# Performance work log

Hardware: AMD Instinct MI355X
Metric: run time of the kernel (lower is better)

Reference implementation:

```python
import jax, jax.numpy as jnp
from jax import lax
import numpy as np

D_MODEL = 2048
BATCH = 2
SEQ = 4096
DEPTH = 4
DEC_BATCH = 8
DEC_SEQ = 8
PAST_LEN = 16384

N_EVEN = (DEPTH + 1) // 2
N_ODD = DEPTH // 2
EPS = 1e-6
NEG_BIG = -1e30

H_A = 8
DH_A = 128
W_A = H_A * DH_A
DILATED_GROUPS = ((128, 1), (512, 4), (2048, 16))
WINDOW_MAX = 2048
ATTN_BLOCK = 128

W_B = 1024
H_B = 8
BH_B = W_B // H_B
CONV_B = 4
LRU_C = 8.0

H_C = 8
DK_C = 128
DV_C = 128
KEY_C = H_C * DK_C
W_C = H_C * DV_C

H_D = 4
DK_D = 128
DV_D = 256
KEY_D = H_D * DK_D
W_D = H_D * DV_D
GATE_RANK = 16
GLA_TAU = 16.0
CHUNK = 64

D_FF = 5504
CONV_F = 3

IN_AB = 3 * W_A + 2 * W_B
MIX_AB = W_A + W_B
IN_CD = 2 * KEY_C + 2 * W_C + 2 * KEY_D + 2 * W_D + GATE_RANK
MIX_CD = W_C + W_D


F32 = jnp.float32


def rmsnorm(x, g):
    xf = x.astype(F32)
    y = xf * lax.rsqrt(jnp.mean(xf * xf, axis=-1, keepdims=True) + EPS)
    return (y * g.astype(F32)).astype(x.dtype)


def split_cols(z, sizes):
    idx = np.cumsum(sizes)[:-1].tolist()
    return jnp.split(z, idx, axis=-1)


def causal_dwconv(x, buf, w, b):
    width = w.shape[0]
    T = x.shape[1]
    xp = jnp.concatenate([buf.astype(x.dtype), x], axis=1)
    y = b
    for j in range(width):
        y = y + w[j] * xp[:, j:j + T]
    return y, xp[:, xp.shape[1] - (width - 1):]


def dilated_attn_prompt(q, k, v, window, dilation):
    Bb, S, H, Dh = q.shape
    n = window // dilation
    QB = ATTN_BLOCK
    span = dilation * QB
    Sp = -(-S // span) * span
    NB = Sp // span

    def split(t):
        t = jnp.pad(t, ((0, 0), (0, Sp - S), (0, 0), (0, 0)))
        t = t.reshape(Bb, NB, QB, dilation, H, Dh)
        return jnp.transpose(t, (0, 3, 1, 2, 4, 5))

    def with_prev(t):
        prev = jnp.pad(t, ((0, 0), (0, 0), (1, 0), (0, 0), (0, 0), (0, 0)))[:, :, :-1]
        return jnp.concatenate([prev, t], axis=3)

    qb = split(q)
    kb = with_prev(split(k))
    vb = with_prev(split(v))
    s = jnp.einsum('brnihd,brnjhd->brnhij', qb, kb).astype(F32) * (Dh ** -0.5)
    nb = jnp.arange(NB)[:, None, None]
    ii = jnp.arange(QB)[None, :, None]
    jj = jnp.arange(2 * QB)[None, None, :]
    rel = ii - jj + QB
    valid = (rel >= 0) & (rel <= n) & (nb * QB + jj - QB >= 0)
    s = jnp.where(valid[None, None, :, None], s, NEG_BIG)
    m = jnp.max(s, axis=-1, keepdims=True)
    pr = jnp.where(valid[None, None, :, None], jnp.exp(s - m), 0.0)
    den = jnp.sum(pr, axis=-1)
    o = jnp.einsum('brnhij,brnjhd->brnihd', pr, vb.astype(F32)) / jnp.swapaxes(den, 3, 4)[..., None]
    lse = jnp.swapaxes(m[..., 0] + jnp.log(den), 3, 4)
    o = jnp.transpose(o, (0, 2, 3, 1, 4, 5)).reshape(Bb, Sp, H, Dh)[:, :S]
    lse = jnp.transpose(lse, (0, 2, 3, 1, 4)).reshape(Bb, Sp, H)[:, :S]
    return o, lse


def dilated_attn_step(q, kc, vc, window, dilation, L):
    T = q.shape[1]
    Dh = q.shape[-1]
    n = window // dilation
    idx = L + jnp.arange(T)[:, None] - dilation * jnp.arange(n + 1)[None, :]
    valid = idx >= 0
    idx = jnp.maximum(idx, 0)
    kg = jnp.take(kc, idx, axis=1)
    vg = jnp.take(vc, idx, axis=1)
    s = jnp.einsum('bthd,btjhd->bthj', q, kg).astype(F32) * (Dh ** -0.5)
    s = jnp.where(valid[None, :, None, :], s, NEG_BIG)
    m = jnp.max(s, axis=-1, keepdims=True)
    pr = jnp.where(valid[None, :, None, :], jnp.exp(s - m), 0.0)
    den = jnp.sum(pr, axis=-1)
    o = jnp.einsum('bthj,btjhd->bthd', pr, vg.astype(F32)) / den[..., None]
    return o, m[..., 0] + jnp.log(den)


def combine_dilations(res):
    outs = jnp.stack([o for o, _ in res])
    w = jax.nn.softmax(jnp.stack([l for _, l in res]), axis=0)
    return jnp.sum(w[..., None] * outs, axis=0)


def _lin_combine(left, right):
    a_l, u_l = left
    a_r, u_r = right
    return a_l * a_r, a_r * u_l + u_r


def rg_lru(x, h0, wa, ba, wx, bx, lam):
    Bb, T, _ = x.shape
    xf = x.astype(F32)
    xh = xf.reshape(Bb, T, H_B, BH_B)
    r = jax.nn.sigmoid(jnp.einsum('bthi,hij->bthj', xh, wa.astype(F32)).reshape(Bb, T, W_B) + ba)
    ig = jax.nn.sigmoid(jnp.einsum('bthi,hij->bthj', xh, wx.astype(F32)).reshape(Bb, T, W_B) + bx)
    log_a = -LRU_C * r * jax.nn.softplus(-lam.astype(F32))
    a = jnp.exp(log_a)
    u = jnp.sqrt(-jnp.expm1(2.0 * log_a)) * (ig * xf)
    u = u.at[:, 0].add(a[:, 0] * h0.astype(F32))
    _, h = lax.associative_scan(_lin_combine, (a, u), axis=1)
    return h, h[:, -1]


def chunk_gla(q, k, v, lg, s0):
    Bb, T, H, K = q.shape
    V = v.shape[-1]
    c = min(CHUNK, T)
    Tp = -(-T // c) * c

    def to_chunks(t):
        t = jnp.pad(t.astype(F32), ((0, 0), (0, Tp - T), (0, 0), (0, 0)))
        return jnp.moveaxis(t.reshape(Bb, Tp // c, c, H, t.shape[-1]), 1, 0)

    tri = jnp.tril(jnp.ones((c, c), bool))[None, :, :, None, None]

    def step(S, inp):
        qc, kc, vc, gc = inp
        b = jnp.cumsum(gc, axis=1)
        o_inter = jnp.einsum('bthk,bhkv->bthv', qc * jnp.exp(b), S)
        diff = b[:, :, None] - b[:, None, :]
        decay = jnp.where(tri, jnp.exp(jnp.where(tri, diff, 0.0)), 0.0)
        A = jnp.einsum('bthk,bshk,btshk->bhts', qc, kc, decay)
        o_intra = jnp.einsum('bhts,bshv->bthv', A, vc)
        b_last = b[:, -1]
        kdec = kc * jnp.exp(b_last[:, None] - b)
        S_new = jnp.exp(b_last)[..., None] * S + jnp.einsum('bshk,bshv->bhkv', kdec, vc)
        return S_new, o_inter + o_intra

    s_T, o = lax.scan(step, s0.astype(F32), (to_chunks(q), to_chunks(k), to_chunks(v), to_chunks(lg)))
    o = jnp.moveaxis(o, 0, 1).reshape(Bb, Tp, H, V)[:, :T]
    return o, s_T


def mix_ab(hn, p, i, kv_buf, conv_buf, h0):
    Bb, T, _ = hn.shape
    q, k, v, xb, gb = split_cols(hn @ p['w_in_ab'][i], (W_A, W_A, W_A, W_B, W_B))
    q = rmsnorm(q.reshape(Bb, T, H_A, DH_A), p['q_norm'][i])
    k = rmsnorm(k.reshape(Bb, T, H_A, DH_A), p['k_norm'][i])
    v = v.reshape(Bb, T, H_A, DH_A)
    if kv_buf is None:
        res = [dilated_attn_prompt(q, k, v, w, d) for (w, d) in DILATED_GROUPS]
        new_kv = jnp.stack([k, v], axis=2)[:, T - min(WINDOW_MAX, T):]
    else:
        L = kv_buf.shape[1]
        kc = jnp.concatenate([kv_buf[:, :, 0].astype(k.dtype), k], axis=1)
        vc = jnp.concatenate([kv_buf[:, :, 1].astype(v.dtype), v], axis=1)
        res = [dilated_attn_step(q, kc, vc, w, d, L) for (w, d) in DILATED_GROUPS]
        new_kv = jnp.stack([k, v], axis=2)
    o_a = combine_dilations(res).reshape(Bb, T, W_A)
    xc, new_conv = causal_dwconv(xb, conv_buf, p['lru_conv_w'][i], p['lru_conv_b'][i])
    hs, h_last = rg_lru(xc, h0, p['lru_wa'][i], p['lru_ba'][i], p['lru_wx'][i], p['lru_bx'][i], p['lru_lambda'][i])
    o_b = hs * jax.nn.gelu(gb.astype(F32))
    y = jnp.concatenate([o_a, o_b], axis=-1).astype(hn.dtype) @ p['w_out_ab'][i]
    return y, new_kv, new_conv, h_last


def mix_cd(hn, p, i, lb, s_c0, s_d0):
    Bb, T, _ = hn.shape
    qc, fc, ic, gc, qd, kd, vd, rd, ad = split_cols(
        hn @ p['w_in_cd'][i], (KEY_C, KEY_C, W_C, W_C, KEY_D, KEY_D, W_D, W_D, GATE_RANK))
    zf = fc.astype(F32).reshape(Bb, T, H_C, DK_C)
    lbh = lb.reshape(H_C, DK_C)
    log_f = jnp.log(lbh + (1.0 - lbh) * jax.nn.sigmoid(zf))
    k_c = (1.0 - lbh) * jax.nn.sigmoid(-zf)
    o_c, s_c = chunk_gla(qc.reshape(Bb, T, H_C, DK_C), k_c, ic.reshape(Bb, T, H_C, DV_C), log_f, s_c0)
    o_c = rmsnorm(o_c, p['hgrn_norm'][i]) * jax.nn.silu(gc.astype(F32).reshape(Bb, T, H_C, DV_C))
    z_a = ad.astype(F32) @ p['gla_wg2'][i].astype(F32) + p['gla_bg'][i]
    log_alpha = (jax.nn.log_sigmoid(z_a) / GLA_TAU).reshape(Bb, T, H_D, DK_D)
    o_d, s_d = chunk_gla(qd.reshape(Bb, T, H_D, DK_D) * (DK_D ** -0.5), kd.reshape(Bb, T, H_D, DK_D),
                         vd.reshape(Bb, T, H_D, DV_D), log_alpha, s_d0)
    o_d = rmsnorm(o_d, p['gla_norm'][i]) * jax.nn.silu(rd.astype(F32).reshape(Bb, T, H_D, DV_D))
    y = jnp.concatenate([o_c.reshape(Bb, T, W_C), o_d.reshape(Bb, T, W_D)], axis=-1).astype(hn.dtype) @ p['w_out_cd'][i]
    return y, s_c, s_d


def conv_ffn(hn, p, layer, buf):
    g, u = split_cols(hn @ p['ffn_w_up'][layer], (D_FF, D_FF))
    gc, new_buf = causal_dwconv(g, buf, p['ffn_conv_w'][layer], p['ffn_conv_b'][layer])
    return (jax.nn.silu(gc) * u) @ p['ffn_w_down'][layer], new_buf


def run_trunk(x, p, st):
    Bb = x.shape[0]
    dt = x.dtype
    pr = jax.nn.softmax(p['hgrn_lb_logits'].astype(F32), axis=0)
    lower_bounds = jnp.cumsum(pr, axis=0) - pr[0]
    kvs, convs, hs, shg, sgl, ffs = [], [], [], [], [], []
    for layer in range(DEPTH):
        i = layer // 2
        hn = rmsnorm(x, p['norm_mix'][layer])
        if layer % 2 == 0:
            if st is None:
                kv_buf = None
                conv_buf = jnp.zeros((Bb, CONV_B - 1, W_B), dt)
                h0 = jnp.zeros((Bb, W_B), F32)
            else:
                kv_buf, conv_buf, h0 = st[0][i], st[1][i], st[2][i]
            y, n_kv, n_conv, n_h = mix_ab(hn, p, i, kv_buf, conv_buf, h0)
            kvs.append(n_kv)
            convs.append(n_conv)
            hs.append(n_h)
        else:
            if st is None:
                s_c0 = jnp.zeros((Bb, H_C, DK_C, DV_C), F32)
                s_d0 = jnp.zeros((Bb, H_D, DK_D, DV_D), F32)
            else:
                s_c0, s_d0 = st[3][i], st[4][i]
            y, n_c, n_d = mix_cd(hn, p, i, lower_bounds[i], s_c0, s_d0)
            shg.append(n_c)
# ... rest of the reference not shown
```

## Files before the change

### kernel.hip

```cpp
#include <hip/hip_runtime.h>
namespace mk {
#define MK_LAS __attribute__((address_space(3)))
#define MK_GAS __attribute__((address_space(1)))
typedef unsigned short bf16_t;
typedef short bf16x8 __attribute__((ext_vector_type(8)));
typedef short s16x4 __attribute__((ext_vector_type(4)));
typedef float f32x4 __attribute__((ext_vector_type(4)));
typedef float f32x2 __attribute__((ext_vector_type(2)));
typedef unsigned u32x4 __attribute__((ext_vector_type(4)));
typedef unsigned u32x2 __attribute__((ext_vector_type(2)));

constexpr int D = 2048, NB = 2, SEQ = 4096, MP = NB * SEQ, SB = 8, ST = 8, MS = SB * ST, MT = MP + MS;
constexpr int HA = 8, DH = 128, WA = 1024, WB = 1024, HB_ = 8, LA = 2048;
constexpr int N_AB = 5120, N_CD = 7680, N_CD_SRC = 7184, N_CDZ = 7168, FF = 5504, N_UP = 2 * FF;
constexpr int HC = 8, HD_ = 4, DK = 128, DVC = 128, DVD = 256;
constexpr float EPS = 1e-6f;
constexpr int NCHUNK = SEQ / 64;
constexpr int ZC_QC = 0, ZC_KC = 1024, ZC_IC = 2048, ZC_GC = 3072, ZC_QD = 4096, ZC_KD = 4608, ZC_VD = 5120, ZC_RD = 6144;

constexpr size_t MiB = 1u << 20;
constexpr size_t WS_CTL = 0, CTL_BYTES = 1 * MiB;
constexpr size_t WS_WINAB = 1 * MiB, SZ_WINAB = (size_t)N_AB * D * 2;
constexpr size_t WS_WOUTAB = WS_WINAB + 2 * SZ_WINAB, SZ_WOUT = (size_t)D * D * 2;
constexpr size_t WS_WINCD = WS_WOUTAB + 2 * SZ_WOUT, SZ_WINCD = (size_t)N_CD * D * 2;
// ... 541 lines not shown
}
__device__ __forceinline__ void sample_plain(Frame& F, const bf16_t* Wt, const float* rss, int N, int nwg_main, float* dst, int ldd, bool up_map) {
    MK_LAS float* red = (MK_LAS float*)F.lds; int s0, sstep; sample_units_range(F, nwg_main, N / 128, s0, sstep);
    const bf16_t* A = (const bf16_t*)(F.ws + WS_XB16) + (size_t)MP * D;
    for (int su = s0; su < N / 128; su += sstep) {
        sgemm_tile<8>(red, A, Wt, D, 128 * su, F.wave, F.lane);
        const int row = F.tid >> 3, part = F.tid & 7; const float rs = fast_rsq(rss_s(rss, row) * (1.0f / D) + EPS);
        const int col = up_map ? ((su & 1) * FF + (su >> 1) * 128) : 128 * su;
        float* o = dst + (size_t)row * ldd + col + 16 * part;
#pragma unroll
        for (int j = 0; j < 16; ++j) o[j] = sred4<8>(red, row, 16 * part + j) * rs;
        __syncthreads();
    }
}
__device__ __forceinline__ void sample_res(Frame& F, const bf16_t* A, const bf16_t* Wt, int K, float* yout, float* rss_next) {
    MK_LAS float* red = (MK_LAS float*)F.lds; int s0, sstep; sample_units_range(F, 256, D / 16, s0, sstep);
    bf16_t* xb = (bf16_t*)(F.ws + WS_XB16) + (size_t)MP * D;
    for (int su = s0; su < D / 16; su += sstep) {
        sgemm_tile<1>(red, A, Wt, K, 16 * su, F.wave, F.lane);
        const int lane = F.lane; const int row = F.tid >> 3, c2 = 2 * (F.tid & 7); const size_t o = (size_t)row * D + 16 * su + c2;
        const unsigned xo = *(const unsigned*)(xb + o);
        const float v0 = bflo(xo) + sred4<1>(red, row, c2), v1 = bfhi(xo) + sred4<1>(red, row, c2 + 1);
        *(unsigned*)(xb + o) = pk2(v0, v1); if (yout) { yout[o] = v0; yout[o + 1] = v1; }
        float ss = v0 * v0 + v1 * v1; ss += SHX(ss, 1); ss += SHX(ss, 2); ss += SHX(ss, 4);
        if ((F.tid & 7) == 0) rss_next[(size_t)row * 128 + su] = ss;
        __syncthreads();
    }
}

__device__ __forceinline__ void ffn_fixup(Frame& F, int layer) {
    const int gt = F.vcu * 512 + F.tid, NGT = F.G * 512;
    const float* cw = F.in[I_FCW] + (size_t)layer * 3 * FF; const float* cb = F.in[I_FCB] + (size_t)layer * FF;
    const float* ghead = (const float*)(F.ws + WS_GHEAD); const float* gtail = (const float*)(F.ws + WS_GTAIL); bf16_t* HBp = (bf16_t*)(F.ws + WS_Z);
    for (int it = gt; it < 30 * 2 * FF; it += NGT) { const int f = it % FF, r = (it / FF) & 1, ti = it / (2 * FF); const int pm = ti + 1 + (ti >= 15 ? 1 : 0);
        const float g0 = ghead[((size_t)pm * 2 + 0) * (2 * FF) + f], t0 = gtail[((size_t)(pm - 1) * 2 + 0) * FF + f], t1 = gtail[((size_t)(pm - 1) * 2 + 1) * FF + f];
        float gc, uu;
        if (r == 0) { gc = cb[f] + cw[f] * t0 + cw[FF + f] * t1 + cw[2 * FF + f] * g0; uu = ghead[((size_t)pm * 2 + 0) * (2 * FF) + FF + f]; }
        else { const float g1 = ghead[((size_t)pm * 2 + 1) * (2 * FF) + f]; gc = cb[f] + cw[f] * t1 + cw[FF + f] * g0 + cw[2 * FF + f] * g1; uu = ghead[((size_t)pm * 2 + 1) * (2 * FF) + FF + f]; }
        HBp[(size_t)(pm * 256 + r) * FF + f] = (bf16_t)f2bf(silu_f(gc) * uu); }
    const float* gus = (const float*)(F.ws + WS_GUS); const float* sbuf = F.in[I_SFF] + (size_t)layer * SB * 2 * FF;
    for (int it = gt; it < MS * FF; it += NGT) { const int f = it % FF, row = it / FF, t = row & 7, b = row >> 3;
        const float x0 = gus[(size_t)row * N_UP + f];
        const float x1 = (t >= 1) ? gus[(size_t)(row - 1) * N_UP + f] : sbuf[((size_t)b * 2 + 1) * FF + f];
        const float x2 = (t >= 2) ? gus[(size_t)(row - 2) * N_UP + f] : sbuf[((size_t)b * 2 + t) * FF + f];
        const float gc = cb[f] + cw[f] * x2 + cw[FF + f] * x1 + cw[2 * FF + f] * x0;
        HBp[(size_t)(MP + row) * FF + f] = (bf16_t)f2bf(silu_f(gc) * gus[(size_t)row * N_UP + FF + f]);
        if (t >= 6) F.out[O_FFS + (((size_t)layer * SB + b) * 2 + (t - 6)) * FF + f] = x0; }
}
}
namespace mk {
__device__ __forceinline__ s16x4 tr_read4(unsigned addr) { s16x4 r; asm volatile("ds_read_b64_tr_b16 %0, %1\n\ts_waitcnt lgkmcnt(0)" : "=&v"(r) : "v"(addr) : "memory"); return r; }

constexpr int ATT_VSTRIDE = 288;
__device__ __forceinline__ void att_seg(int st, int t0, int& base, int& dil, int& win) {
    if (st < 12) { base = t0 - 128 + 32 * st; dil = 1; win = 128; } else if (st < 18) { base = t0 - 512 + 4 * 32 * (st - 12); dil = 4; win = 512; } else { base = t0 - 2048 + 16 * 32 * (st - 18); dil = 16; win = 2048; }
}
__device__ __forceinline__ void att_load(const bf16_t* Zb, int h, int base, int dil, int lane, bf16x8 (&kf)[2][4], u32x4 (&vv)[8]) {
    const int qi = lane & 15, g = lane >> 4;
#pragma unroll
    for (int kt = 0; kt < 2; ++kt) { int s = base + dil * (16 * kt + qi); s = s < 0 ? 0 : (s > SEQ - 1 ? SEQ - 1 : s); const bf16_t* kp = Zb + (size_t)s * N_AB + WA + h * DH + 8 * g;
#pragma unroll
        for (int q = 0; q < 4; ++q) kf[kt][q] = *(const bf16x8*)(kp + 32 * q); }
#pragma unroll
    for (int j = 0; j < 8; ++j) { const int c = lane + 64 * j, r = c >> 4, ch = c & 15; int s = base + dil * r; s = s < 0 ? 0 : (s > SEQ - 1 ? SEQ - 1 : s);
        vv[j] = *(const u32x4*)(Zb + (size_t)s * N_AB + 2 * WA + h * DH + 8 * ch); }
}
struct AttState { f32x4 o[8]; float mrun, lrun; };
__device__ __forceinline__ void attn_step(AttState& A, const bf16_t* Zb, int h, int t0, int tq, int st, int lane, MK_LAS unsigned char* vt, unsigned trb, const bf16x8 (&qf)[4],
                                          bf16x8 (&kf)[2][4], u32x4 (&vv)[8], bf16x8 (&kn)[2][4], u32x4 (&vn)[8]) {
    const int g = lane >> 4; const float sc = 0.08838834764831845f * 1.44269504089f;
    int base, dil, win; att_seg(st, t0, base, dil, win);
#pragma unroll
    for (int j = 0; j < 8; ++j) { const int c = lane + 64 * j, r = c >> 4, ch = c & 15; *(MK_LAS u32x4*)(vt + r * ATT_VSTRIDE + 16 * ch) = vv[j]; }
    { int nb, nd, nw; att_seg(st + 1 < 23 ? st + 1 : st, t0, nb, nd, nw); att_load(Zb, h, nb, nd, lane, kn, vn); }
    f32x4 sv[2];
#pragma unroll
    for (int kt = 0; kt < 2; ++kt) { sv[kt] = (f32x4){0.f, 0.f, 0.f, 0.f};
#pragma unroll
        for (int q = 0; q < 4; ++q) sv[kt] = __builtin_amdgcn_mfma_f32_16x16x32_bf16(kf[kt][q], qf[q], sv[kt], 0, 0, 0); }
    float mx = -1e30f; bool val[2][4];
#pragma unroll
    for (int kt = 0; kt < 2; ++kt)
#pragma unroll
        for (int e = 0; e < 4; ++e) { const int s = base + dil * (16 * kt + 4 * g + e); const int dist = tq - s; val[kt][e] = (s >= 0) && (dist >= 0) && (dist <= win);
            sv[kt][e] = val[kt][e] ? sv[kt][e] * sc : -1e30f; mx = fmaxf(mx, sv[kt][e]); }
    mx = fmaxf(mx, SHX(mx, 16)); mx = fmaxf(mx, SHX(mx, 32));
    const float mnew = fmaxf(A.mrun, mx), alpha = fast_exp2(A.mrun - mnew); A.mrun = mnew;
    float ps = 0.f; float p[2][4];
#pragma unroll
    for (int kt = 0; kt < 2; ++kt)
#pragma unroll
        for (int e = 0; e < 4; ++e) { p[kt][e] = val[kt][e] ? fast_exp2(sv[kt][e] - mnew) : 0.f; ps += p[kt][e]; }
    A.lrun = A.lrun * alpha + ps;
    union { bf16x8 v; unsigned u[4]; } pf; pf.u[0] = cvt_pk_bf16(p[0][0], p[0][1]); pf.u[1] = cvt_pk_bf16(p[0][2], p[0][3]); pf.u[2] = cvt_pk_bf16(p[1][0], p[1][1]); pf.u[3] = cvt_pk_bf16(p[1][2], p[1][3]);
    s16x4 t0a, t1a, t2a, t3a, t4a, t5a, t6a, t7a, t0b, t1b, t2b, t3b, t4b, t5b, t6b, t7b;
    asm volatile("s_waitcnt lgkmcnt(0)\n\t"
                 "ds_read_b64_tr_b16 %0, %16\n\tds_read_b64_tr_b16 %1, %16 offset:32\n\tds_read_b64_tr_b16 %2, %16 offset:64\n\tds_read_b64_tr_b16 %3, %16 offset:96\n\t"
                 "ds_read_b64_tr_b16 %4, %16 offset:128\n\tds_read_b64_tr_b16 %5, %16 offset:160\n\tds_read_b64_tr_b16 %6, %16 offset:192\n\tds_read_b64_tr_b16 %7, %16 offset:224\n\t"
                 "ds_read_b64_tr_b16 %8, %16 offset:4608\n\tds_read_b64_tr_b16 %9, %16 offset:4640\n\tds_read_b64_tr_b16 %10, %16 offset:4672\n\tds_read_b64_tr_b16 %11, %16 offset:4704\n\t"
                 "ds_read_b64_tr_b16 %12, %16 offset:4736\n\tds_read_b64_tr_b16 %13, %16 offset:4768\n\tds_read_b64_tr_b16 %14, %16 offset:4800\n\tds_read_b64_tr_b16 %15, %16 offset:4832\n\t"
                 "s_waitcnt lgkmcnt(0)"
                 : "=&v"(t0a), "=&v"(t1a), "=&v"(t2a), "=&v"(t3a), "=&v"(t4a), "=&v"(t5a), "=&v"(t6a), "=&v"(t7a), "=&v"(t0b), "=&v"(t1b), "=&v"(t2b), "=&v"(t3b), "=&v"(t4b), "=&v"(t5b), "=&v"(t6b), "=&v"(t7b)
                 : "v"(trb) : "memory");
#define ATT_PV(d, ta, tb) { union { bf16x8 v; s16x4 hh[2]; } vf; vf.hh[0] = ta; vf.hh[1] = tb; A.o[d] = A.o[d] * alpha; A.o[d] = __builtin_amdgcn_mfma_f32_16x16x32_bf16(vf.v, pf.v, A.o[d], 0, 0, 0); }
    ATT_PV(0, t0a, t0b) ATT_PV(1, t1a, t1b) ATT_PV(2, t2a, t2b) ATT_PV(3, t3a, t3b) ATT_PV(4, t4a, t4b) ATT_PV(5, t5a, t5b) ATT_PV(6, t6a, t6b) ATT_PV(7, t7a, t7b)
#undef ATT_PV
}
__device__ __forceinline__ void attn_item(Frame& F, const bf16_t* Z, bf16_t* MIX, int item, MK_LAS unsigned char* vt) {
    const int lane = F.lane, qi = lane & 15, g = lane >> 4;
    const int rho = item & 15, blk = (item >> 4) & 15, h = (item >> 8) & 7, b = item >> 11;
    const int t0 = 256 * blk + rho, tq = t0 + 16 * qi;
    const bf16_t* Zb = Z + (size_t)b * SEQ * N_AB;
    bf16x8 qf[4];
#pragma unroll
    for (int s = 0; s < 4; ++s) qf[s] = *(const bf16x8*)(Zb + (size_t)tq * N_AB + h * DH + 32 * s + 8 * g);
    AttState A;
#pragma unroll
    for (int d = 0; d < 8; ++d) A.o[d] = (f32x4){0.f, 0.f, 0.f, 0.f};
    A.mrun = -1e30f; A.lrun = 0.f;
    const unsigned vbase = (unsigned)(size_t)vt;
    const unsigned trb = vbase + (4 * g + (qi >> 2)) * ATT_VSTRIDE + (4 * (qi & 3)) * 2;
    bf16x8 k0[2][4], k1[2][4]; u32x4 v0[8], v1[8];
    { int base, dil, win; att_seg(0, t0, base, dil, win); att_load(Zb, h, base, dil, lane, k0, v0); }
#pragma unroll 1
    for (int st = 0; st < 22; st += 2) { attn_step(A, Zb, h, t0, tq, st, lane, vt, trb, qf, k0, v0, k1, v1); attn_step(A, Zb, h, t0, tq, st + 1, lane, vt, trb, qf, k1, v1, k0, v0); }
    attn_step(A, Zb, h, t0, tq, 22, lane, vt, trb, qf, k0, v0, k1, v1);
    float lrun = A.lrun; lrun += SHX(lrun, 16); lrun += SHX(lrun, 32);
    const float inv = fast_rcp(lrun);
    bf16_t* op = MIX + ((size_t)b * SEQ + tq) * D + h * DH + 4 * g;
#pragma unroll
    for (int d = 0; d < 8; ++d) { u32x2 w; w.x = cvt_pk_bf16(A.o[d][0] * inv, A.o[d][1] * inv); w.y = cvt_pk_bf16(A.o[d][2] * inv, A.o[d][3] * inv); *(u32x2*)(op + 16 * d) = w; }
}

__device__ __forceinline__ void sattn_item(Frame& F, int i, int item) {
    const int lane = F.lane, li = lane & 15, g = lane >> 4; const int h = item & 7, t = (item >> 3) & 7, b = item >> 6; const int row = b * 8 + t;
    const float* zs = (const float*)(F.ws + WS_ZS); const float* cache = F.in[I_KV] + (size_t)(i * SB + b) * LA * 2 * WA; const float* kvn = F.out + O_KVS + (size_t)(i * SB + b) * ST * 2 * WA;
    float q[8]; { const f32x4 a = *(const f32x4*)(zs + (size_t)row * N_CD + h * DH + 8 * li), c = *(const f32x4*)(zs + (size_t)row * N_CD + h * DH + 8 * li + 4);
#pragma unroll
        for (int j = 0; j < 4; ++j) { q[j] = a[j]; q[4 + j] = c[j]; } }
    float m = -1e30f, l = 0.f, acc[8];
#pragma unroll
    for (int j = 0; j < 8; ++j) acc[j] = 0.f;
    const float sc = 0.08838834764831845f;
    for (int kb = g; kb < 3 * 129; kb += 16) {
        f32x4 kq[4][2], vq[4][2]; bool ok[4];
#pragma unroll
        for (int u = 0; u < 4; ++u) { const int kk = kb + 4 * u; ok[u] = kk < 3 * 129; const int k2 = ok[u] ? kk : 0; const int grp = k2 / 129, j = k2 - grp * 129; const int dil = grp == 0 ? 1 : (grp == 1 ? 4 : 16); const int idx = LA + t - dil * j;
            const float* kp = (idx < LA) ? cache + ((size_t)idx * 2) * WA + h * DH + 8 * li : kvn + ((size_t)(idx - LA) * 2) * WA + h * DH + 8 * li;
            kq[u][0] = *(const f32x4*)kp; kq[u][1] = *(const f32x4*)(kp + 4); vq[u][0] = *(const f32x4*)(kp + WA); vq[u][1] = *(const f32x4*)(kp + WA + 4); }
#pragma unroll
        for (int u = 0; u < 4; ++u) { const f32x4 k0 = kq[u][0], k1 = kq[u][1], v0 = vq[u][0], v1 = vq[u][1];
            float s = (q[0] * k0[0] + q[1] * k0[1]) + (q[2] * k0[2] + q[3] * k0[3]) + (q[4] * k1[0] + q[5] * k1[1]) + (q[6] * k1[2] + q[7] * k1[3]);
            s += SHX(s, 1); s += SHX(s, 2); s += SHX(s, 4); s += SHX(s, 8); s *= sc;
            if (ok[u]) { const float mn = fmaxf(m, s), al = fast_exp(m - mn), pw = fast_exp(s - mn); l = l * al + pw; m = mn;
#pragma unroll
                for (int jj = 0; jj < 4; ++jj) { acc[jj] = acc[jj] * al + pw * v0[jj]; acc[4 + jj] = acc[4 + jj] * al + pw * v1[jj]; } } } }
    float mm = fmaxf(m, SHX(m, 16)); mm = fmaxf(mm, SHX(mm, 32)); const float f = fast_exp(m - mm); l *= f; l += SHX(l, 16); l += SHX(l, 32);
#pragma unroll
    for (int j = 0; j < 8; ++j) { acc[j] *= f; acc[j] += SHX(acc[j], 16); acc[j] += SHX(acc[j], 32); }
    if (g == 0) { const float inv = fast_rcp(l); u32x4 w; w.x = pk2(acc[0] * inv, acc[1] * inv); w.y = pk2(acc[2] * inv, acc[3] * inv); w.z = pk2(acc[4] * inv, acc[5] * inv); w.w = pk2(acc[6] * inv, acc[7] * inv);
        *(u32x4*)((bf16_t*)(F.ws + WS_MIX) + (size_t)(MP + row) * D + h * DH + 8 * li) = w; }
}

constexpr int LRU_SEG = 256, LRU_NSEG = SEQ / LRU_SEG;
__device__ __forceinline__ void lru_unit(Frame& F, int i, int unit, const bf16_t* Z, bf16_t* MIX) {
    const int seg = unit & 15, hB = (unit >> 4) & 7, b = unit >> 7; const int tid = F.tid, lane = F.lane, w = F.wave, fr = lane & 15, g = lane >> 4;
    MK_LAS float* xc = (MK_LAS float*)F.lds; constexpr int LDX = 132;
    const int ch0 = hB * 128; const int c = ch0 + 16 * w + fr;
    bf16_t* CB = (bf16_t*)(F.ws + WS_SC); float* SUM = (float*)(F.ws + WS_LG);
    const bf16_t* Wl = (const bf16_t*)(F.ws + WS_WLRU) + (size_t)((i * 8 + hB) * 2) * 128 * 128;
    bf16x8 wf[2][4];
#pragma unroll
    for (int gt = 0; gt < 2; ++gt)
#pragma unroll
        for (int s = 0; s < 4; ++s) wf[gt][s] = *(const bf16x8*)(Wl + ((size_t)gt * 128 + 16 * w + fr) * 128 + 32 * s + 8 * g);
    const float ba = F.in[I_LBA][i * WB + c], bx = F.in[I_LBX][i * WB + c]; const float lam = F.in[I_LLAM][i * WB + c];
    const float dk = -8.0f * softplus_acc(-lam);
    const int sc8 = 8 * (tid & 15), stl = tid >> 4;
    float cwv[4][8], cbv[8];
#pragma unroll
    for (int j = 0; j < 8; ++j) { cbv[j] = F.in[I_LCB][i * WB + ch0 + sc8 + j];
#pragma unroll
        for (int tp = 0; tp < 4; ++tp) cwv[tp][j] = F.in[I_LCW][((size_t)i * 4 + tp) * WB + ch0 + sc8 + j]; }
    float hcar = 0.f, pcar = 1.f;
// ... 33 lines not shown
            const float tot_p = SHL(ip, 48 + fr), tot_h = SHL(ih, 48 + fr);
            hcar = tot_p * hcar + tot_h; pcar = pcar * tot_p;
#pragma unroll
            for (int e = 0; e < 4; ++e) { const float hv = P[e] * hin + H[e]; const size_t row = (size_t)b * SEQ + tb + 16 * mt + 4 * g + e; const float ge = gelu_tanh_f(gbv[e]);
                MIX[row * D + WA + c] = (bf16_t)f2bf(hv * ge); CB[row * WB + c] = (bf16_t)f2bf(pin * P[e] * ge); }
        }
        __syncthreads();
    }
    if (g == 0) { float* sp = SUM + ((size_t)((b * 8 + hB) * LRU_NSEG + seg) * 2) * 128 + 16 * w + fr; sp[0] = pcar; sp[128] = hcar; }
}
__device__ __forceinline__ void lru_fix_item(Frame& F, int i, int item) {
    const int tid = F.tid; MK_LAS float* hin = (MK_LAS float*)F.lds;
    const float* SUM = (const float*)(F.ws + WS_LG); const bf16_t* CB = (const bf16_t*)(F.ws + WS_SC); bf16_t* MIX = (bf16_t*)(F.ws + WS_MIX);
    int b, seg, sub; if (item < 240) { b = item / 120; const int r = item % 120; seg = 1 + r / 8; sub = r % 8; } else { b = item - 240; seg = LRU_NSEG; sub = 0; }
    for (int c = tid; c < WB; c += 512) { const int hB = c >> 7, cc = c & 127; float h = 0.f; const float* sp = SUM + ((size_t)((b * 8 + hB) * LRU_NSEG) * 2) * 128 + cc;
        for (int s = 0; s < seg; ++s) h = sp[(size_t)s * 256] * h + sp[(size_t)s * 256 + 128];
        if (item < 240) hin[c] = h; else F.out[O_HP + ((size_t)i * NB + b) * WB + c] = h; }
    LDS_WAIT(); __syncthreads();
    if (item < 240) {
#pragma unroll
        for (int j = 0; j < 8; ++j) { const int gi = tid + 512 * j, tl = gi >> 7, c8 = (gi & 127) * 8; const size_t row = (size_t)b * SEQ + seg * LRU_SEG + 32 * sub + tl;
            const u32x4 cv = *(const u32x4*)(CB + row * WB + c8); u32x4 mv = *(const u32x4*)(MIX + row * D + WA + c8); const f32x4 h0 = *(const MK_LAS f32x4*)(hin + c8), h1 = *(const MK_LAS f32x4*)(hin + c8 + 4);
            mv.x = pk2(bflo(mv.x) + bflo(cv.x) * h0[0], bfhi(mv.x) + bfhi(cv.x) * h0[1]); mv.y = pk2(bflo(mv.y) + bflo(cv.y) * h0[2], bfhi(mv.y) + bfhi(cv.y) * h0[3]);
            mv.z = pk2(bflo(mv.z) + bflo(cv.z) * h1[0], bfhi(mv.z) + bfhi(cv.z) * h1[1]); mv.w = pk2(bflo(mv.w) + bflo(cv.w) * h1[2], bfhi(mv.w) + bfhi(cv.w) * h1[3]);
            *(u32x4*)(MIX + row * D + WA + c8) = mv; } }
    __syncthreads();
}
__device__ __forceinline__ void slru_unit(Frame& F, int i, int unit) {
    const int b = unit >> 3, hB = unit & 7, tid = F.tid; const float* zs = (const float*)(F.ws + WS_ZS);
    MK_LAS float* xc = (MK_LAS float*)F.lds;
    MK_LAS float* gr = xc + 1024;
    MK_LAS float* gi = gr + 1024;
    const int ch0 = hB * 128;
    for (int e = tid; e < 1024; e += 512) { const int cc = e & 127, t = e >> 7; const int c = ch0 + cc; float y = F.in[I_LCB][i * WB + c];
#pragma unroll
        for (int tp = 0; tp < 4; ++tp) { const int tt = t - 3 + tp; const float v = (tt >= 0) ? zs[(size_t)(b * 8 + tt) * N_CD + 3 * WA + c] : F.in[I_SCONV][(((size_t)i * SB + b) * 3 + (tt + 3)) * WB + c];
            y += F.in[I_LCW][((size_t)i * 4 + tp) * WB + c] * v; }
        xc[t * 128 + cc] = y; }
    __syncthreads();
    for (int e = tid; e < 2048; e += 512) { const int cc = e & 127, t = (e >> 7) & 7, gate = e >> 10; const float* W = F.in[gate ? I_LWX : I_LWA] + (size_t)(i * 8 + hB) * 128 * 128; float s = 0.f;
        for (int k = 0; k < 128; ++k) s += xc[t * 128 + k] * W[(size_t)k * 128 + cc];
        const int c = ch0 + cc; s += F.in[gate ? I_LBX : I_LBA][i * WB + c]; (gate ? gi : gr)[t * 128 + cc] = sigmoid_f(s); }
    __syncthreads();
    if (tid < 128) { const int cc = tid, c = ch0 + cc; const float lam = F.in[I_LLAM][i * WB + c]; const float spl = softplus_acc(-lam);
        float h = F.in[I_SH][((size_t)i * SB + b) * WB + c];
        for (int t = 0; t < 8; ++t) { const float la = -8.0f * gr[t * 128 + cc] * spl, a = fast_exp(la); const float u = fast_sqrt(one_minus_exp(2.0f * la)) * gi[t * 128 + cc] * xc[t * 128 + cc];
            h = a * h + u; const float gb = zs[(size_t)(b * 8 + t) * N_CD + 3 * WA + WB + c];
            const float ge = gelu_tanh_f(gb);
            ((bf16_t*)(F.ws + WS_MIX))[(size_t)(MP + b * 8 + t) * D + WA + c] = (bf16_t)f2bf(h * ge); }
        F.out[O_HS + ((size_t)i * SB + b) * WB + c] = h; }
    __syncthreads();
}

template <int WHAT  > __device__ __forceinline__ void mixer_ab(Frame& F, int i, int qid) {
    const bf16_t* Z = (const bf16_t*)(F.ws + WS_Z); bf16_t* MIX = (bf16_t*)(F.ws + WS_MIX);
    constexpr int N_LRU = 256, N_SLRU = 64, N_SATT = 64, N_ATT = 512, N_ALL = N_LRU + N_SLRU + N_SATT + N_ATT;
    for (;;) { const int u = q_next(F, qid); if (u >= N_ALL) break;
        if (WHAT == 1 && u < N_LRU + N_SLRU + N_SATT) continue; if (WHAT == 2 && u >= N_LRU) break;
        if (u < N_LRU) lru_unit(F, i, u, Z, MIX);
        else if (u < N_LRU + N_SLRU) slru_unit(F, i, u - N_LRU);
        else if (u < N_LRU + N_SLRU + N_SATT) sattn_item(F, i, (u - N_LRU - N_SLRU) * 8 + F.wave);
        else attn_item(F, Z, MIX, (u - N_LRU - N_SLRU - N_SATT) * 8 + F.wave, F.lds + F.wave * (32 * ATT_VSTRIDE)); }
}
__device__ __forceinline__ void mixer_ab_fix(Frame& F, int i, int qid) { (void)qid; for (int u = F.vcu; u < 242; u += F.G) lru_fix_item(F, i, u); }
}
namespace mk {
struct GlaCfg { int H, V, qcol, kcol, vcol, gcol, lgld, mixcol; const float* lg; const float* gain; bf16_t* sc; };
__device__ __forceinline__ GlaCfg gla_cfg(Frame& F, int i, int kind) {
    GlaCfg c;
    if (kind == 0) { c.H = HC; c.V = DVC; c.qcol = ZC_QC; c.kcol = ZC_KC; c.vcol = ZC_IC; c.gcol = ZC_GC; c.lgld = 1024; c.mixcol = 0; c.lg = (const float*)(F.ws + WS_LG); c.gain = F.in[I_HGN] + i * DVC; c.sc = (bf16_t*)(F.ws + WS_SC); }
    else { c.H = HD_; c.V = DVD; c.qcol = ZC_QD; c.kcol = ZC_KD; c.vcol = ZC_VD; c.gcol = ZC_RD; c.lgld = 512; c.mixcol = 1024; c.lg = (const float*)(F.ws + WS_LG) + (size_t)MP * 1024; c.gain = F.in[I_GLN] + i * DVD; c.sc = (bf16_t*)(F.ws + WS_SC) + (size_t)NB * HC * NCHUNK * DVC * 128; }
    return c;
}
__device__ __forceinline__ void x2_unit(Frame& F, int i, int unit) {
    const int kind = unit >> 7; const int u = unit & 127; const GlaCfg c = gla_cfg(F, i, kind);
    const int nvs = c.V / 16; const int vs = u % nvs, hd = (u / nvs) % c.H, b = u / (nvs * c.H);
    const int lane = F.lane, w = F.wave, fr = lane & 15, g = lane >> 4;
    const bf16_t* Z = (const bf16_t*)(F.ws + WS_Z) + (size_t)b * SEQ * N_CDZ; const float* LG = c.lg + (size_t)b * SEQ * c.lgld + hd * 128 + 16 * w + fr;
    const bf16_t* Kp = Z + c.kcol + hd * 128 + 16 * w + fr; const bf16_t* Vp = Z + c.vcol + hd * c.V + 16 * vs + fr;
    bf16_t* SCp = c.sc + ((size_t)(b * c.H + hd) * NCHUNK) * c.V * 128 + (size_t)(16 * vs + fr) * 128 + 16 * w + 4 * g;
    f32x4 S = (f32x4){0.f, 0.f, 0.f, 0.f};
    float nlg[2][8]; unsigned short nkv[2][8], nvv[2][8];
#pragma unroll
    for (int ks = 0; ks < 2; ++ks)
#pragma unroll
        for (int j = 0; j < 8; ++j) { const size_t t = 32 * ks + 8 * g + j; nlg[ks][j] = LG[t * c.lgld]; nkv[ks][j] = Kp[t * N_CDZ]; nvv[ks][j] = Vp[t * N_CDZ]; }
#pragma unroll 1
    for (int ck = 0; ck < NCHUNK; ++ck) {
        float lg[2][8]; unsigned short kv[2][8], vv[2][8];
#pragma unroll
        for (int ks = 0; ks < 2; ++ks)
#pragma unroll
            for (int j = 0; j < 8; ++j) { lg[ks][j] = nlg[ks][j]; kv[ks][j] = nkv[ks][j]; vv[ks][j] = nvv[ks][j]; }
        if (ck + 1 < NCHUNK) { const size_t t0 = 64 * (ck + 1) + 8 * g;
            auto pl = launder(LG + t0 * c.lgld); auto pk = launder(Kp + t0 * N_CDZ); auto pv = launder(Vp + t0 * N_CDZ);
#pragma unroll
            for (int ks = 0; ks < 2; ++ks) {
#pragma unroll
                for (int j = 0; j < 8; ++j) { nlg[ks][j] = pl[(size_t)j * c.lgld]; nkv[ks][j] = pk[(size_t)j * N_CDZ]; nvv[ks][j] = pv[(size_t)j * N_CDZ]; }
                pl = launder(pl + (size_t)32 * c.lgld); pk = launder(pk + (size_t)32 * N_CDZ); pv = launder(pv + (size_t)32 * N_CDZ); } }
        { u32x2 wv; wv.x = cvt_pk_bf16(S[0], S[1]); wv.y = cvt_pk_bf16(S[2], S[3]); *(u32x2*)(SCp + (size_t)ck * c.V * 128) = wv; }
        float tot[2];
#pragma unroll
        for (int ks = 0; ks < 2; ++ks) {
#pragma unroll
            for (int j = 1; j < 8; ++j) lg[ks][j] += lg[ks][j - 1];
            float inc = lg[ks][7];
            { const float p = SHUP(inc, 16); if (g >= 1) inc += p; }
            { const float p = SHUP(inc, 32); if (g >= 2) inc += p; }
            float ex = SHUP(inc, 16); if (g == 0) ex = 0.f;
            tot[ks] = SHL(inc, 48 + fr);
#pragma unroll
            for (int j = 0; j < 8; ++j) lg[ks][j] += ex + (ks ? tot[0] : 0.f);
        }
        const float blast = tot[0] + tot[1];
// ... 86 lines not shown
            *(MK_LAS unsigned short*)(KH + t * LDQ + 2 * ch) = (unsigned short)f2bf(kf * fast_exp(fminf(bmid - bb, 80.f))); }
        constexpr int CPR = V / 8;
        for (int e = tid; e < 64 * CPR; e += 512) { const int t = e / CPR, chk = e % CPR; *(MK_LAS u32x4*)(VT + t * LDV + 16 * chk) = *(const u32x4*)(Z + (size_t)t * N_CDZ + c.vcol + hd * V + 8 * chk); }
    }
    LDS_WAIT(); __syncthreads();
    { const int ti = w >> 1;
#pragma unroll
        for (int jj = 0; jj < 2; ++jj) { const int sj = 2 * (w & 1) + jj; f32x4 a = (f32x4){0.f, 0.f, 0.f, 0.f};
            if (sj <= ti) {
#pragma unroll
                for (int ks = 0; ks < 4; ++ks) { const bf16x8 qa = *(const MK_LAS bf16x8*)(QH + (16 * ti + fr) * LDQ + 64 * ks + 16 * g), kb = *(const MK_LAS bf16x8*)(KH + (16 * sj + fr) * LDQ + 64 * ks + 16 * g);
                    a = __builtin_amdgcn_mfma_f32_16x16x32_bf16(qa, kb, a, 0, 0, 0); } }
#pragma unroll
            for (int e = 0; e < 4; ++e) { const int t = 16 * ti + 4 * g + e, s = 16 * sj + fr; *(MK_LAS unsigned short*)(AM + t * LDA + 2 * s) = (unsigned short)f2bf(s <= t ? a[e] : 0.f); } } }
    LDS_WAIT(); __syncthreads();
    const int mt = w & 3, vh = w >> 2; f32x4 o[NT];
#pragma unroll
    for (int n = 0; n < NT; ++n) o[n] = (f32x4){0.f, 0.f, 0.f, 0.f};
    const unsigned vtb = (unsigned)(size_t)VT; const int q4 = fr >> 2, p4 = fr & 3;
#pragma unroll
    for (int ks = 0; ks < 2; ++ks) { if (32 * ks <= 16 * mt + 15) { const bf16x8 aa = *(const MK_LAS bf16x8*)(AM + (16 * mt + fr) * LDA + 64 * ks + 16 * g);
#pragma unroll
            for (int n = 0; n < NT; ++n) { const int vc = (V / 2) * vh + 16 * n; const unsigned a0 = vtb + (32 * ks + 8 * g + q4) * LDV + (vc + 4 * p4) * 2, a1 = a0 + 4 * LDV;
                union { bf16x8 v; s16x4 h[2]; } vf; vf.h[0] = tr_read4(a0); vf.h[1] = tr_read4(a1);
                o[n] = __builtin_amdgcn_mfma_f32_16x16x32_bf16(aa, vf.v, o[n], 0, 0, 0); } } }
    { const bf16_t* SCp = c.sc + (((size_t)(b * c.H + hd) * NCHUNK + ck) * V) * 128;
#pragma unroll
        for (int ks = 0; ks < 4; ++ks) { const bf16x8 qa = *(const MK_LAS bf16x8*)(QE + (16 * mt + fr) * LDQ + 64 * ks + 16 * g);
#pragma unroll
            for (int n = 0; n < NT; ++n) { const int vc = (V / 2) * vh + 16 * n + fr; const bf16x8 sb = *(const bf16x8*)(SCp + (size_t)vc * 128 + 32 * ks + 8 * g);
                o[n] = __builtin_amdgcn_mfma_f32_16x16x32_bf16(qa, sb, o[n], 0, 0, 0); } } }
    float ss[4];
#pragma unroll
    for (int e = 0; e < 4; ++e) { float s = 0.f;
#pragma unroll
        for (int n = 0; n < NT; ++n) s += o[n][e] * o[n][e];
        s += SHX(s, 1); s += SHX(s, 2); s += SHX(s, 4); s += SHX(s, 8); ss[e] = s; }
    if (fr == 0) {
#pragma unroll
        for (int e = 0; e < 4; ++e) SS[vh * 64 + 16 * mt + 4 * g + e] = ss[e]; }
    LDS_WAIT(); __syncthreads();
    bf16_t* MIX = (bf16_t*)(F.ws + WS_MIX) + ((size_t)b * SEQ + tb) * D + c.mixcol + hd * V;
#pragma unroll
    for (int e = 0; e < 4; ++e) { const int t = 16 * mt + 4 * g + e; const float rs = fast_rsq((SS[t] + SS[64 + t]) * (1.0f / V) + EPS);
#pragma unroll
        for (int n = 0; n < NT; ++n) { const int vc = (V / 2) * vh + 16 * n + fr; const float gt = bf2f(Z[(size_t)t * N_CDZ + c.gcol + hd * V + vc]);
            MIX[(size_t)t * D + vc] = (bf16_t)f2bf(o[n][e] * rs * c.gain[vc] * silu_f(gt)); } }
    __syncthreads();
}
__device__ __forceinline__ void x3_unit(Frame& F, int i, int unit) {
    if (unit < NB * HC * NCHUNK) { const GlaCfg c = gla_cfg(F, i, 0); x3_unit_t<DVC>(F, c, unit / (HC * NCHUNK), (unit / NCHUNK) % HC, unit % NCHUNK); }
    else { const int u = unit - NB * HC * NCHUNK; const GlaCfg c = gla_cfg(F, i, 1); x3_unit_t<DVD>(F, c, u / (HD_ * NCHUNK), (u / NCHUNK) % HD_, u % NCHUNK); }
}
__device__ __forceinline__ void mixer_cd_x2(Frame& F, int i, int qid) {
    for (;;) { const int u = q_next(F, qid); if (u >= 256 + 96) break; if (u < 256) x2_unit(F, i, u); else scd_unit(F, i, u - 256); }
}
__device__ __forceinline__ void mixer_cd_x3(Frame& F, int i, int qid) {
    constexpr int NU = NB * HC * NCHUNK + NB * HD_ * NCHUNK;
    (void)qid; for (int u = F.vcu; u < NU; u += F.G) x3_unit(F, i, u);
}
}
namespace mk {
#define PHASE_FRAME(Fp) Frame Fp = F0; asm volatile("" : "+s"(Fp.wave)); Fp.tid = opaque_tid(Fp.wave); Fp.lane = Fp.tid & 63
__device__ __forceinline__ void ffn_part(Frame& F0, const XcdBarrier& bar, int layer, bool last) {
    { PHASE_FRAME(F); Gemm g{(const bf16_t*)(F.ws + WS_XB16), (const bf16_t*)(F.ws + WS_WUP + layer * SZ_WUP), MP, N_UP, D}; StaticOrder S; S.init(MP, N_UP, F.G, opaque_bid());
      EpiUp E{(bf16_t*)(F.ws + WS_Z), rss_ptr(F, 2 * layer + 1), F.in[I_FCW] + (size_t)layer * 3 * FF, F.in[I_FCB] + (size_t)layer * FF, (float*)(F.ws + WS_GHEAD), (float*)(F.ws + WS_GTAIL), F.out + O_FFP + (size_t)layer * NB * 2 * FF};
      gemm_phase<EpiUp>(F.lds, g, S, E, F.wave);
#if MK_PROBE == 9
      gemm_phase<EpiUp>(F.lds, g, S, E, F.wave);
#elif MK_PROBE == 19
      xcd_barrier(bar, F0.wave); gemm_phase<EpiUp>(F.lds, g, S, E, F.wave);
#endif
    }
    { PHASE_FRAME(F); const bf16_t* Bt = (const bf16_t*)(F.ws + WS_WUP + layer * SZ_WUP);
      sample_plain(F, Bt, rss_sptr(F, 2 * layer + 1), N_UP, 32 * (N_UP / 256), (float*)(F.ws + WS_GUS), N_UP, true); }
    xcd_barrier(bar, F0.wave);
    { PHASE_FRAME(F); ffn_fixup(F, layer); }
#if MK_PROBE == 10
    xcd_barrier(bar, F0.wave); { PHASE_FRAME(F); ffn_fixup(F, layer); }
#endif
    xcd_barrier(bar, F0.wave);
    { PHASE_FRAME(F); Gemm g{(const bf16_t*)(F.ws + WS_Z), (const bf16_t*)(F.ws + WS_WDN + layer * SZ_WDN), MP, D, FF}; StaticOrder S; S.init(MP, D, F.G, opaque_bid());
      EpiRes E{(bf16_t*)(F.ws + WS_XB16), last ? F.out + O_YP : nullptr, rss_ptr(F, 2 * layer + 2)};
      gemm_phase<EpiRes>(F.lds, g, S, E, F.wave);
#if MK_PROBE == 12
      { EpiRes E2{(bf16_t*)(F.ws + WS_LG), nullptr, (float*)(F.ws + WS_LG + 104 * MiB)}; gemm_phase<EpiRes>(F.lds, g, S, E2, F.wave); }
#endif
    }
    { PHASE_FRAME(F); const bf16_t* Bt = (const bf16_t*)(F.ws + WS_WDN + layer * SZ_WDN);
      sample_res(F, (const bf16_t*)(F.ws + WS_Z) + (size_t)MP * FF, Bt, FF, last ? F.out + O_YS : nullptr, rss_sptr(F, 2 * layer + 2)); }
    xcd_barrier(bar, F0.wave);
}
__device__ __forceinline__ void out_part(Frame& F0, const XcdBarrier& bar, int layer, const bf16_t* Wt) {
    PHASE_FRAME(F);
    Gemm g{(const bf16_t*)(F.ws + WS_MIX), Wt, MP, D, D}; StaticOrder S; S.init(MP, D, F.G, opaque_bid());
    EpiRes E{(bf16_t*)(F.ws + WS_XB16), nullptr, rss_ptr(F, 2 * layer + 1)};
    gemm_phase<EpiRes>(F.lds, g, S, E, F.wave);
#if MK_PROBE == 11
    { EpiRes E2{(bf16_t*)(F.ws + WS_LG), nullptr, (float*)(F.ws + WS_LG + 104 * MiB)}; gemm_phase<EpiRes>(F.lds, g, S, E2, F.wave); }
#endif
    { PHASE_FRAME(F2); sample_res(F2, (const bf16_t*)(F2.ws + WS_MIX) + (size_t)MP * D, Wt, D, nullptr, rss_sptr(F2, 2 * layer + 1)); }
    xcd_barrier(bar, F0.wave);
}

__global__ void __launch_bounds__(512, 2) mega_fwd(Args args) {
    extern __shared__ __attribute__((aligned(16))) unsigned char lds_raw[];
    Frame F0; Frame& F = F0; F.lds = (MK_LAS unsigned char*)lds_raw; F.ws = args.ws; F.out = args.out; F.in = args.in; F.ctl = (unsigned*)(args.ws + WS_CTL);
    F.wave = __builtin_amdgcn_readfirstlane((int)threadIdx.x >> 6); asm volatile("" : "+s"(F.wave));
// ... 96 lines not shown
```

Measured before the change: 4.652 ms.

## Split dilated attention into two passes per 256-row block with partial-state handoff

Prefill attention work is regrouped from per-wave items covering all 23 segments into per-block items of 8 waves. Each block first runs the 5 dense-window segments on 16-consecutive-query tiles and writes partial softmax state (o, max, sum) to a workspace buffer. After a block barrier it runs the 11 dilated segments on the strided-query tiles, resuming from that state. The aim is better K/V locality per pass and half as many queue items. The cost is an extra fp32 round-trip through global memory and a __syncthreads between passes. Frame tid/lane are also rematerialised per queue item to limit register live ranges.

```diff
diff --git a/kernel.hip b/kernel.hip
--- a/kernel.hip
+++ b/kernel.hip
@@ -617,9 +617,8 @@
 __device__ __forceinline__ s16x4 tr_read4(unsigned addr) { s16x4 r; asm volatile("ds_read_b64_tr_b16 %0, %1\n\ts_waitcnt lgkmcnt(0)" : "=&v"(r) : "v"(addr) : "memory"); return r; }
 
 constexpr int ATT_VSTRIDE = 288;
-__device__ __forceinline__ void att_seg(int st, int t0, int& base, int& dil, int& win) {
-    if (st < 12) { base = t0 - 128 + 32 * st; dil = 1; win = 128; } else if (st < 18) { base = t0 - 512 + 4 * 32 * (st - 12); dil = 4; win = 512; } else { base = t0 - 2048 + 16 * 32 * (st - 18); dil = 16; win = 2048; }
-}
+constexpr int ATT_PLD = 132;
+struct AttTile { int tq0, tqs, kb0, dil, win, nst; };
 __device__ __forceinline__ void att_load(const bf16_t* Zb, int h, int base, int dil, int lane, bf16x8 (&kf)[2][4], u32x4 (&vv)[8]) {
     const int qi = lane & 15, g = lane >> 4;
 #pragma unroll
@@ -631,13 +630,12 @@
         vv[j] = *(const u32x4*)(Zb + (size_t)s * N_AB + 2 * WA + h * DH + 8 * ch); }
 }
 struct AttState { f32x4 o[8]; float mrun, lrun; };
-__device__ __forceinline__ void attn_step(AttState& A, const bf16_t* Zb, int h, int t0, int tq, int st, int lane, MK_LAS unsigned char* vt, unsigned trb, const bf16x8 (&qf)[4],
+__device__ __forceinline__ void attn_step(AttState& A, const bf16_t* Zb, int h, int tq, int base, int dil, int win, int nbase, int ndil, int lane, MK_LAS unsigned char* vt, unsigned trb, const bf16x8 (&qf)[4],
                                           bf16x8 (&kf)[2][4], u32x4 (&vv)[8], bf16x8 (&kn)[2][4], u32x4 (&vn)[8]) {
     const int g = lane >> 4; const float sc = 0.08838834764831845f * 1.44269504089f;
-    int base, dil, win; att_seg(st, t0, base, dil, win);
 #pragma unroll
     for (int j = 0; j < 8; ++j) { const int c = lane + 64 * j, r = c >> 4, ch = c & 15; *(MK_LAS u32x4*)(vt + r * ATT_VSTRIDE + 16 * ch) = vv[j]; }
-    { int nb, nd, nw; att_seg(st + 1 < 23 ? st + 1 : st, t0, nb, nd, nw); att_load(Zb, h, nb, nd, lane, kn, vn); }
+    att_load(Zb, h, nbase, ndil, lane, kn, vn);
     f32x4 sv[2];
 #pragma unroll
     for (int kt = 0; kt < 2; ++kt) { sv[kt] = (f32x4){0.f, 0.f, 0.f, 0.f};
@@ -671,30 +669,51 @@
     ATT_PV(0, t0a, t0b) ATT_PV(1, t1a, t1b) ATT_PV(2, t2a, t2b) ATT_PV(3, t3a, t3b) ATT_PV(4, t4a, t4b) ATT_PV(5, t5a, t5b) ATT_PV(6, t6a, t6b) ATT_PV(7, t7a, t7b)
 #undef ATT_PV
 }
-__device__ __forceinline__ void attn_item(Frame& F, const bf16_t* Z, bf16_t* MIX, int item, MK_LAS unsigned char* vt) {
+__device__ __forceinline__ void att_seg(bool passB, int t0, int st, int& base, int& dil, int& win) {
+    if (!passB) { base = t0 - 128 + 32 * st; dil = 1; win = 128; }
+    else if (st < 6) { base = t0 - 512 + 128 * st; dil = 4; win = 512; } else { base = t0 - 2048 + 512 * (st - 6); dil = 16; win = 2048; }
+}
+template <bool PASSB> __device__ __forceinline__ void attn_tile(Frame& F, const bf16_t* Zb, bf16_t* MIXb, float* PB, int h, int t0blk, int tile, MK_LAS unsigned char* vt) {
+    constexpr int NST = PASSB ? 11 : 5;
     const int lane = F.lane, qi = lane & 15, g = lane >> 4;
-    const int rho = item & 15, blk = (item >> 4) & 15, h = (item >> 8) & 7, b = item >> 11;
-    const int t0 = 256 * blk + rho, tq = t0 + 16 * qi;
-    const bf16_t* Zb = Z + (size_t)b * SEQ * N_AB;
+    const int t0 = PASSB ? t0blk + tile : t0blk + 16 * tile;
+    const int tq = PASSB ? t0 + 16 * qi : t0 + qi; const int tl = tq - t0blk;
     bf16x8 qf[4];
 #pragma unroll
     for (int s = 0; s < 4; ++s) qf[s] = *(const bf16x8*)(Zb + (size_t)tq * N_AB + h * DH + 32 * s + 8 * g);
-    AttState A;
-#pragma unroll
-    for (int d = 0; d < 8; ++d) A.o[d] = (f32x4){0.f, 0.f, 0.f, 0.f};
-    A.mrun = -1e30f; A.lrun = 0.f;
+    AttState A; float* pb = PB + (size_t)tl * ATT_PLD;
+    if (PASSB) {
+#pragma unroll
+        for (int d = 0; d < 8; ++d) A.o[d] = *(const f32x4*)(pb + 16 * d + 4 * g);
+        A.mrun = pb[128]; A.lrun = g == 0 ? pb[129] : 0.f;
+    } else {
+#pragma unroll
+        for (int d = 0; d < 8; ++d) A.o[d] = (f32x4){0.f, 0.f, 0.f, 0.f};
+        A.mrun = -1e30f; A.lrun = 0.f; }
     const unsigned vbase = (unsigned)(size_t)vt;
     const unsigned trb = vbase + (4 * g + (qi >> 2)) * ATT_VSTRIDE + (4 * (qi & 3)) * 2;
     bf16x8 k0[2][4], k1[2][4]; u32x4 v0[8], v1[8];
-    { int base, dil, win; att_seg(0, t0, base, dil, win); att_load(Zb, h, base, dil, lane, k0, v0); }
+    { int base, dil, win; att_seg(PASSB, t0, 0, base, dil, win); att_load(Zb, h, base, dil, lane, k0, v0); }
 #pragma unroll 1
-    for (int st = 0; st < 22; st += 2) { attn_step(A, Zb, h, t0, tq, st, lane, vt, trb, qf, k0, v0, k1, v1); attn_step(A, Zb, h, t0, tq, st + 1, lane, vt, trb, qf, k1, v1, k0, v0); }
-    attn_step(A, Zb, h, t0, tq, 22, lane, vt, trb, qf, k0, v0, k1, v1);
+    for (int st = 0; st + 1 < NST; st += 2) { int b0, d0, w0, b1, d1, w1, b2, d2, w2; att_seg(PASSB, t0, st, b0, d0, w0); att_seg(PASSB, t0, st + 1, b1, d1, w1); att_seg(PASSB, t0, st + 2 < NST ? st + 2 : st + 1, b2, d2, w2);
+        attn_step(A, Zb, h, tq, b0, d0, w0, b1, d1, lane, vt, trb, qf, k0, v0, k1, v1); attn_step(A, Zb, h, tq, b1, d1, w1, b2, d2, lane, vt, trb, qf, k1, v1, k0, v0); }
+    { int b0, d0, w0; att_seg(PASSB, t0, NST - 1, b0, d0, w0); attn_step(A, Zb, h, tq, b0, d0, w0, b0, d0, lane, vt, trb, qf, k0, v0, k1, v1); }
     float lrun = A.lrun; lrun += SHX(lrun, 16); lrun += SHX(lrun, 32);
-    const float inv = fast_rcp(lrun);
-    bf16_t* op = MIX + ((size_t)b * SEQ + tq) * D + h * DH + 4 * g;
-#pragma unroll
-    for (int d = 0; d < 8; ++d) { u32x2 w; w.x = cvt_pk_bf16(A.o[d][0] * inv, A.o[d][1] * inv); w.y = cvt_pk_bf16(A.o[d][2] * inv, A.o[d][3] * inv); *(u32x2*)(op + 16 * d) = w; }
+    if (PASSB) { const float inv = fast_rcp(lrun); bf16_t* op = MIXb + (size_t)tq * D + h * DH + 4 * g;
+#pragma unroll
+        for (int d = 0; d < 8; ++d) { u32x2 w; w.x = cvt_pk_bf16(A.o[d][0] * inv, A.o[d][1] * inv); w.y = cvt_pk_bf16(A.o[d][2] * inv, A.o[d][3] * inv); *(u32x2*)(op + 16 * d) = w; }
+    } else {
+#pragma unroll
+        for (int d = 0; d < 8; ++d) *(f32x4*)(pb + 16 * d + 4 * g) = A.o[d];
+        if (g == 0) { pb[128] = A.mrun; pb[129] = lrun; } }
+}
+__device__ __forceinline__ void attn_block(Frame& F, const bf16_t* Z, bf16_t* MIX, int item) {
+    const int blk = item & 15, h = (item >> 4) & 7, b = item >> 7; const int w = F.wave;
+    const bf16_t* Zb = Z + (size_t)b * SEQ * N_AB; bf16_t* MIXb = MIX + (size_t)b * SEQ * D; float* PB = (float*)(F.ws + WS_LG + MiB) + (size_t)item * 256 * ATT_PLD;
+    MK_LAS unsigned char* vt = F.lds + w * (32 * ATT_VSTRIDE);
+    attn_tile<false>(F, Zb, MIXb, PB, h, 256 * blk, 2 * w, vt); attn_tile<false>(F, Zb, MIXb, PB, h, 256 * blk, 2 * w + 1, vt);
+    VM_WAIT(); __syncthreads();
+    attn_tile<true>(F, Zb, MIXb, PB, h, 256 * blk, 2 * w, vt); attn_tile<true>(F, Zb, MIXb, PB, h, 256 * blk, 2 * w + 1, vt);
 }
 
 __device__ __forceinline__ void sattn_item(Frame& F, int i, int item) {
@@ -834,15 +853,16 @@
     __syncthreads();
 }
 
-template <int WHAT  > __device__ __forceinline__ void mixer_ab(Frame& F, int i, int qid) {
-    const bf16_t* Z = (const bf16_t*)(F.ws + WS_Z); bf16_t* MIX = (bf16_t*)(F.ws + WS_MIX);
-    constexpr int N_LRU = 256, N_SLRU = 64, N_SATT = 64, N_ATT = 512, N_ALL = N_LRU + N_SLRU + N_SATT + N_ATT;
-    for (;;) { const int u = q_next(F, qid); if (u >= N_ALL) break;
+template <int WHAT  > __device__ __forceinline__ void mixer_ab(Frame& F0, int i, int qid) {
+    const bf16_t* Z = (const bf16_t*)(F0.ws + WS_Z); bf16_t* MIX = (bf16_t*)(F0.ws + WS_MIX);
+    constexpr int N_LRU = 256, N_SLRU = 64, N_SATT = 64, N_ATT = 256, N_ALL = N_LRU + N_SLRU + N_SATT + N_ATT;
+    for (;;) { const int u = q_next(F0, qid); if (u >= N_ALL) break;
+        Frame F = F0; F.tid = opaque_tid(F0.wave); F.lane = F.tid & 63;
         if (WHAT == 1 && u < N_LRU + N_SLRU + N_SATT) continue; if (WHAT == 2 && u >= N_LRU) break;
         if (u < N_LRU) lru_unit(F, i, u, Z, MIX);
         else if (u < N_LRU + N_SLRU) slru_unit(F, i, u - N_LRU);
         else if (u < N_LRU + N_SLRU + N_SATT) sattn_item(F, i, (u - N_LRU - N_SLRU) * 8 + F.wave);
-        else attn_item(F, Z, MIX, (u - N_LRU - N_SLRU - N_SATT) * 8 + F.wave, F.lds + F.wave * (32 * ATT_VSTRIDE)); }
+        else attn_block(F, Z, MIX, u - N_LRU - N_SLRU - N_SATT); }
 }
 __device__ __forceinline__ void mixer_ab_fix(Frame& F, int i, int qid) { (void)qid; for (int u = F.vcu; u < 242; u += F.G) lru_fix_item(F, i, u); }
 }
@@ -1035,8 +1055,8 @@
     if (unit < NB * HC * NCHUNK) { const GlaCfg c = gla_cfg(F, i, 0); x3_unit_t<DVC>(F, c, unit / (HC * NCHUNK), (unit / NCHUNK) % HC, unit % NCHUNK); }
     else { const int u = unit - NB * HC * NCHUNK; const GlaCfg c = gla_cfg(F, i, 1); x3_unit_t<DVD>(F, c, u / (HD_ * NCHUNK), (u / NCHUNK) % HD_, u % NCHUNK); }
 }
-__device__ __forceinline__ void mixer_cd_x2(Frame& F, int i, int qid) {
-    for (;;) { const int u = q_next(F, qid); if (u >= 256 + 96) break; if (u < 256) x2_unit(F, i, u); else scd_unit(F, i, u - 256); }
+__device__ __forceinline__ void mixer_cd_x2(Frame& F0, int i, int qid) {
+    for (;;) { const int u = q_next(F0, qid); if (u >= 256 + 96) break; Frame F = F0; F.tid = opaque_tid(F0.wave); F.lane = F.tid & 63; if (u < 256) x2_unit(F, i, u); else scd_unit(F, i, u - 256); }
 }
 __device__ __forceinline__ void mixer_cd_x3(Frame& F, int i, int qid) {
     constexpr int NU = NB * HC * NCHUNK + NB * HD_ * NCHUNK;
```

After: 4.649 ms. No clear change (-0.1%).
